# Kernel tuning notes

Hardware: AMD Instinct MI355X
Metric: run time of the kernel (lower is better)

Reference implementation:

```python
"""One inference step (DEPTH layers) of a hybrid decoder with parallel head groups.

Each layer: RMSNorm -> ONE combined input projection whose columns are split into
  retention group  : q, k, v, output gate g   (RET_HEADS heads of width RET_HD)
  short-conv group : B, C, xt                  (CONV_WIDTH channels, CONV_GROUPS channel groups)
Retention (RetNet, multi-scale per-head decay, rotary xPos-style phases, chunkwise
recurrent form, per-head GroupNorm, swish output gate) and the gated short conv
y = B * conv3(C * xt) run side by side on the same normalised input. Their outputs
are concatenated and mapped by ONE output projection, added to the residual; then
RMSNorm -> SwiGLU FFN -> residual. One final RMSNorm.

Inputs:
  x_prompt   (BATCH, SEQ, D_MODEL)          positions 0..SEQ-1, fresh sequences
  x_sample   (DEC_BATCH, DEC_SEQ, D_MODEL)  positions PAST_LEN..PAST_LEN+DEC_SEQ-1
  state_conv (DEPTH, DEC_BATCH, CONV_K-1, CONV_WIDTH)   last 2 conv-input rows
  state_ret  (DEPTH, DEC_BATCH, RET_HEADS, RET_HD, RET_HD) retention state S
  weights with leading DEPTH axis, plus the final norm gain.
Outputs (tuple):
  y_prompt          (BATCH, SEQ, D_MODEL)
  y_sample          (DEC_BATCH, DEC_SEQ, D_MODEL)
  new_conv_prompt   (DEPTH, BATCH, CONV_K-1, CONV_WIDTH)
  new_ret_prompt    (DEPTH, BATCH, RET_HEADS, RET_HD, RET_HD)
  new_conv_sample   (DEPTH, DEC_BATCH, CONV_K-1, CONV_WIDTH)
  new_ret_sample    (DEPTH, DEC_BATCH, RET_HEADS, RET_HD, RET_HD)
"""
import math
import jax, jax.numpy as jnp
from jax import lax
import numpy as np

D_MODEL = 1024
BATCH = 8
SEQ = 2048
DEPTH = 1
DEC_BATCH = 128
DEC_SEQ = 8
PAST_LEN = 16384

MIX_WIDTH = D_MODEL
RET_WIDTH = MIX_WIDTH // 2
RET_HEADS = 4
RET_HD = RET_WIDTH // RET_HEADS
CONV_WIDTH = MIX_WIDTH - RET_WIDTH
CONV_K = 3
RET_CHUNK = 128
ROPE_BASE = 10000.0
D_FF = ((8 * D_MODEL + 3 * 256 - 1) // (3 * 256)) * 256
IN_COLS = 4 * RET_WIDTH + 3 * CONV_WIDTH
NORM_EPS = 1e-6
GN_EPS = 1e-5


def rmsnorm(x, g):
    x32 = x.astype(jnp.float32)
    y = x32 * lax.rsqrt(jnp.mean(x32 * x32, axis=-1, keepdims=True) + NORM_EPS)
    return (y * g.astype(jnp.float32)).astype(x.dtype)


def rotary(t, pos):
    half = t.shape[-1] // 2
    inv = ROPE_BASE ** (-jnp.arange(half, dtype=jnp.float32) / half)
    ang = pos[:, None] * inv[None, :]
    cos = jnp.cos(ang)[None, :, None, :]
    sin = jnp.sin(ang)[None, :, None, :]
    t32 = t.astype(jnp.float32)
    t1, t2 = t32[..., :half], t32[..., half:]
    return jnp.concatenate([t1 * cos - t2 * sin, t1 * sin + t2 * cos], axis=-1)


def retention_chunkwise(q, k, v, state0):
    """Exact retention S_n = gamma S_{n-1} + k_n^T v_n, o_n = q_n S_n, chunkwise.
    q,k,v: (B, L, H, D) float32; state0: (B, H, D, D) float32."""
    B, L, H, D = q.shape
    C = math.gcd(L, RET_CHUNK)
    n = L // C
    log_g = jnp.log1p(-jnp.exp2(-5.0 - jnp.arange(H, dtype=jnp.float32)))
    idx = jnp.arange(C, dtype=jnp.float32)
    diff = idx[:, None] - idx[None, :]
    causal = diff >= 0
    decay = jnp.where(causal[None], jnp.exp(jnp.where(causal, diff, 0.0)[None] * log_g[:, None, None]), 0.0)
    xi = jnp.exp((idx[None, :] + 1.0) * log_g[:, None])
    zeta = jnp.exp((C - 1.0 - idx[None, :]) * log_g[:, None])
    g_chunk = jnp.exp(C * log_g)

    def to_chunks(t):
        return t.reshape(B, n, C, H, D).transpose(1, 0, 3, 2, 4)

    def step(R, xs):
        qc, kc, vc = xs
        scores = jnp.einsum('bhid,bhjd->bhij', qc, kc) * decay[None]
        o = jnp.einsum('bhij,bhjv->bhiv', scores, vc)
        o = o + jnp.einsum('bhid,bhdv->bhiv', qc, R) * xi[None, :, :, None]
        R_new = R * g_chunk[None, :, None, None] + jnp.einsum(
            'bhjd,bhjv->bhdv', kc * zeta[None, :, :, None], vc)
        return R_new, o

    R_fin, o = lax.scan(step, state0, (to_chunks(q), to_chunks(k), to_chunks(v)))
    o = o.transpose(1, 0, 3, 2, 4).reshape(B, L, H, D)
    return o, R_fin


def layer(x, conv_state, ret_state, pos0, norm1_g, w_in, conv_w, ret_gn_g, w_out,
          norm2_g, w_gate, w_up, w_down):
    B, L, _ = x.shape
    h = rmsnorm(x, norm1_g)
    proj = h @ w_in
    splits = np.cumsum([RET_WIDTH] * 4 + [CONV_WIDTH] * 2).tolist()
    q, k, v, g, bg, cg, xt = jnp.split(proj, splits, axis=-1)

    pos = pos0 + jnp.arange(L, dtype=jnp.float32)
    qh = rotary(q.reshape(B, L, RET_HEADS, RET_HD), pos)
    kh = rotary(k.reshape(B, L, RET_HEADS, RET_HD), pos) * (RET_HD ** -0.5)
    vh = v.reshape(B, L, RET_HEADS, RET_HD).astype(jnp.float32)
    o, R_new = retention_chunkwise(qh, kh, vh, ret_state.astype(jnp.float32))
    mu = jnp.mean(o, axis=-1, keepdims=True)
    var = jnp.mean(jnp.square(o - mu), axis=-1, keepdims=True)
    o = ((o - mu) * lax.rsqrt(var + GN_EPS)).reshape(B, L, RET_WIDTH) * ret_gn_g.astype(jnp.float32)
    o_ret = (jax.nn.silu(g.astype(jnp.float32)) * o).astype(x.dtype)

    u = cg * xt
    ext = jnp.concatenate([conv_state.astype(u.dtype), u], axis=1)
    conv_y = sum(conv_w[j] * ext[:, j:j + L] for j in range(CONV_K))
    conv_new = ext[:, L:]
    o_conv = bg * conv_y

    x = x + jnp.concatenate([o_ret, o_conv.astype(x.dtype)], axis=-1) @ w_out

    h2 = rmsnorm(x, norm2_g)
    x = x + (jax.nn.silu(h2 @ w_gate) * (h2 @ w_up)) @ w_down
    return x, conv_new, R_new


def setup_inputs(seed: int = 0) -> dict:
    key = jax.random.key(seed)
    ks = jax.random.split(key, 16)
    f32 = jnp.float32
    nrm = lambda k, s, sc: jax.random.normal(k, s, f32) * sc
    return {
        "x_prompt": nrm(ks[0], (BATCH, SEQ, D_MODEL), 1.0),
        "x_sample": nrm(ks[1], (DEC_BATCH, DEC_SEQ, D_MODEL), 1.0),
        "state_conv": nrm(ks[2], (DEPTH, DEC_BATCH, CONV_K - 1, CONV_WIDTH), 1.0),
        "state_ret": nrm(ks[3], (DEPTH, DEC_BATCH, RET_HEADS, RET_HD, RET_HD), 0.5),
        "norm1_g": 1.0 + nrm(ks[4], (DEPTH, D_MODEL), 0.01),
        "w_in": nrm(ks[5], (DEPTH, D_MODEL, IN_COLS), D_MODEL ** -0.5),
        "conv_w": nrm(ks[6], (DEPTH, CONV_K, CONV_WIDTH), 0.5),
        "ret_gn_g": 1.0 + nrm(ks[7], (DEPTH, RET_WIDTH), 0.01),
        "w_out": nrm(ks[8], (DEPTH, MIX_WIDTH, D_MODEL), MIX_WIDTH ** -0.5),
        "norm2_g": 1.0 + nrm(ks[9], (DEPTH, D_MODEL), 0.01),
        "w_gate": nrm(ks[10], (DEPTH, D_MODEL, D_FF), D_MODEL ** -0.5),
        "w_up": nrm(ks[11], (DEPTH, D_MODEL, D_FF), D_MODEL ** -0.5),
        "w_down": nrm(ks[12], (DEPTH, D_FF, D_MODEL), D_FF ** -0.5),
        "norm_f_g": 1.0 + nrm(ks[13], (D_MODEL,), 0.01),
    }


def reference(x_prompt, x_sample, state_conv, state_ret, norm1_g, w_in, conv_w, ret_gn_g,
              w_out, norm2_g, w_gate, w_up, w_down, norm_f_g):
    hp, hs = x_prompt, x_sample
    cp_list, rp_list, cs_list, rs_list = [], [], [], []
    for l in range(DEPTH):
        params = (norm1_g[l], w_in[l], conv_w[l], ret_gn_g[l], w_out[l],
                  norm2_g[l], w_gate[l], w_up[l], w_down[l])
        conv0 = jnp.zeros((BATCH, CONV_K - 1, CONV_WIDTH), x_prompt.dtype)
        ret0 = jnp.zeros((BATCH, RET_HEADS, RET_HD, RET_HD), jnp.float32)
        hp, cp, rp = layer(hp, conv0, ret0, 0.0, *params)
        hs, cs, rs = layer(hs, state_conv[l], state_ret[l], float(PAST_LEN), *params)
        cp_list.append(cp); rp_list.append(rp); cs_list.append(cs); rs_list.append(rs)
    y_prompt = rmsnorm(hp, norm_f_g)
    y_sample = rmsnorm(hs, norm_f_g)
    new_conv_prompt = jnp.stack(cp_list)
    new_ret_prompt = jnp.stack(rp_list)
    new_conv_sample = jnp.stack(cs_list)
    new_ret_sample = jnp.stack(rs_list)
    return (y_prompt, y_sample, new_conv_prompt, new_ret_prompt, new_conv_sample, new_ret_sample)
```

## Files before the change

### kernel.hip

```cpp
#include <hip/hip_runtime.h>
#include <hip/hip_cooperative_groups.h>
#include <cstdio>
#include <cstdint>
namespace cg = cooperative_groups;
#define MK_N_LAUNCHES 1
namespace pg8 {
#define PG8_LAS __attribute__((address_space(3)))
typedef unsigned short bf16_t;
typedef short bf16x8 __attribute__((ext_vector_type(8)));
typedef float f32x4 __attribute__((ext_vector_type(4)));
typedef unsigned u32x4 __attribute__((ext_vector_type(4)));
constexpr int BM = 256, BK = 64, HALF = 128, HTB = HALF * BK * 2  , STAGE_BYTES = 8 * HTB, NXCD = 8, WGM = 8;

__host__ __device__ __forceinline__ int lds_byte(int r, int c) { const int st = (r >> 4) * 2 + (c >> 5), rr = r & 15, cc = c & 31, ob = rr * 64 + cc * 2; return st * 1024 + (ob ^ (((ob >> 9) & 1) << 5)); }
__host__ __device__ __forceinline__ void stage_rc(int b, int& R, int& C) { const int st = b / 1024, sb = b % 1024, swz = sb ^ (((sb >> 9) & 1) << 5); R = (st >> 1) * 16 + swz / 64; C = (st & 1) * 32 + (swz % 64) / 2; }
__host__ __device__ __forceinline__ int perm32(int rho) { const int n = rho >> 4, i = rho & 15; return 8 * (i >> 2) + 4 * n + (i & 3); }

struct Unit { int pm, pn; };
struct Gemm { const bf16_t* A; const bf16_t* Bt; int M, N, K; };

struct StaticOrder {
    int nM, nN, nwg, G, c;
    __host__ __device__ void init(int M, int N, int G_, int c_) { nM = M / BM; nN = N / BM; nwg = nM * nN; G = G_; c = c_; }
    __host__ __device__ bool next(int i, Unit& u) const {
// ... 294 lines not shown
__device__ __forceinline__ void tr_frags4(unsigned img, unsigned lane, unsigned c, bf16x8 (&f)[4]) {
    const unsigned a0 = img + tr_addr16(lane, c, 0, 0), a1 = img + tr_addr16(lane, c, 0, 1);
    s16x4 r0, r1, r2, r3, r4, r5, r6, r7;
    asm volatile("ds_read_b64_tr_b16 %0, %8\n\t"
                 "ds_read_b64_tr_b16 %1, %9\n\t"
                 "ds_read_b64_tr_b16 %2, %8 offset:8192\n\t"
                 "ds_read_b64_tr_b16 %3, %9 offset:8192\n\t"
                 "ds_read_b64_tr_b16 %4, %8 offset:16384\n\t"
                 "ds_read_b64_tr_b16 %5, %9 offset:16384\n\t"
                 "ds_read_b64_tr_b16 %6, %8 offset:24576\n\t"
                 "ds_read_b64_tr_b16 %7, %9 offset:24576\n\t"
                 "s_waitcnt lgkmcnt(0)"
                 : "=&v"(r0), "=&v"(r1), "=&v"(r2), "=&v"(r3), "=&v"(r4), "=&v"(r5), "=&v"(r6), "=&v"(r7)
                 : "v"(a0), "v"(a1) : "memory");
    f[0] = (bf16x8){r0[0], r0[1], r0[2], r0[3], r1[0], r1[1], r1[2], r1[3]};
    f[1] = (bf16x8){r2[0], r2[1], r2[2], r2[3], r3[0], r3[1], r3[2], r3[3]};
    f[2] = (bf16x8){r4[0], r4[1], r4[2], r4[3], r5[0], r5[1], r5[2], r5[3]};
    f[3] = (bf16x8){r6[0], r6[1], r6[2], r6[3], r7[0], r7[1], r7[2], r7[3]};
}
#define MFMA16(a, b, c) __builtin_amdgcn_mfma_f32_16x16x32_bf16((a), (b), (c), 0, 0, 0)

template <bool SCALE>
__device__ __forceinline__ void stage_tile(LAS unsigned char* img, const bf16* src, size_t pitch, int tid, float zl) {
    v4u v[4];
#pragma unroll
    for (int k = 0; k < 4; ++k) { const int id = tid + 512 * k, row = id >> 4, ch = id & 15; v[k] = *(const v4u*)(src + (size_t)row * pitch + ch * 8); }
#pragma unroll
    for (int k = 0; k < 4; ++k) { const int id = tid + 512 * k, row = id >> 4, ch = id & 15;
        v4u w = v[k];
        if (SCALE) { f32x4 a, b; unpack8(w, a, b); const float z = __builtin_amdgcn_exp2f((float)(127 - row) * zl); w = pack8(a * z, b * z); }
        *(LAS v4u*)(img + off_b(row, ch)) = w; }
}

__device__ __forceinline__ void kv_unit(LAS unsigned char* lds, const bf16* proj, float* kv, int unit, int tid) {
    const int b = unit >> 6, h = (unit >> 4) & 3, c = unit & 15, row0 = b * SEQ + c * 128;
    const int lane = tid & 63, w = __builtin_amdgcn_readfirstlane(tid >> 6), fr = lane & 15, fq = lane >> 4;
    const float l2g = log2_gamma(h);
    LAS unsigned char* Kimg = lds; LAS unsigned char* Vimg = lds + 32768;
    stage_tile<true>(Kimg, proj + (size_t)row0 * PROJW + 512 + h * 128, PROJW, tid, l2g);
    stage_tile<false>(Vimg, proj + (size_t)row0 * PROJW + 1024 + h * 128, PROJW, tid, 0.f);
    __syncthreads();
    bf16x8 aK[4]; tr_frags4((unsigned)(size_t)Kimg, lane, w, aK);
    float* o = kv + (size_t)unit * 16384 + (size_t)(16 * w + 4 * fq) * 128 + fr;
#pragma unroll
    for (int nb = 0; nb < 8; ++nb) {
        bf16x8 bV[4]; tr_frags4((unsigned)(size_t)Vimg, lane, nb, bV);
        f32x4 acc = {0.f, 0.f, 0.f, 0.f};
#pragma unroll
        for (int s = 0; s < 4; ++s) acc = MFMA16(aK[s], bV[s], acc);
#pragma unroll
        for (int e = 0; e < 4; ++e) o[e * 128 + nb * 16] = acc[e];
    }
    __syncthreads();
}

__device__ __forceinline__ void sample_unit(LAS unsigned char* lds, const bf16* proj, const float* state_ret, const float* gn_g, bf16* mix, float* new_ret, int unit, int tid) {
    const int b = unit >> 2, h = unit & 3, row0 = NPROMPT + b * 8;
    const int lane = tid & 63, w = __builtin_amdgcn_readfirstlane(tid >> 6);
    LAS float* qT = (LAS float*)lds;
    LAS float* kzT = qT + 1024;
    LAS float* kT = kzT + 1024;
    LAS float* vs = kT + 1024;
    LAS float* sc = vs + 1024;
    LAS float* po = sc + 64;
    const float l2g = log2_gamma(h);
#pragma unroll
    for (int k2 = 0; k2 < 2; ++k2) {
        const int e = tid + 512 * k2, i = e >> 7, d = e & 127;
        const bf16* base = proj + (size_t)(row0 + i) * PROJW + h * 128 + d;
        const float q = bf2f(base[0]), k = bf2f(base[512]), v = bf2f(base[1024]);
        qT[d * 8 + i] = q; kT[d * 8 + i] = k; kzT[d * 8 + i] = k * __builtin_amdgcn_exp2f((float)(7 - i) * l2g); vs[i * 128 + d] = v;
    }
    __syncthreads();
    if (tid < 64) {
        const int i = tid >> 3, j = tid & 7; float s = 0.f;
        for (int d = 0; d < 128; ++d) s += qT[d * 8 + i] * kT[d * 8 + j];
        sc[i * 8 + j] = (j <= i) ? s * __builtin_amdgcn_exp2f((float)(i - j) * l2g) : 0.f;
    }
    const int v4 = (tid & 31) * 4, dg = tid >> 5;
    f32x4 vv[8], pacc[8];
#pragma unroll
    for (int j = 0; j < 8; ++j) { vv[j] = *(const LAS f32x4*)(vs + j * 128 + v4); pacc[j] = (f32x4){0.f, 0.f, 0.f, 0.f}; }
    const float g8 = __builtin_amdgcn_exp2f(8.0f * l2g);
    const float* Rin = state_ret + (size_t)(b * 4 + h) * 16384 + v4;
    float* Rout = new_ret + (size_t)(b * 4 + h) * 16384 + v4;
    f32x4 rr[8];
#pragma unroll
    for (int dd = 0; dd < 8; ++dd) rr[dd] = *(const f32x4*)(Rin + (size_t)(dg * 8 + dd) * 128);
#pragma unroll
    for (int dd = 0; dd < 8; ++dd) {
        const int d = dg * 8 + dd; const f32x4 r = rr[dd];
        const f32x4 q0 = *(const LAS f32x4*)(qT + d * 8), q1 = *(const LAS f32x4*)(qT + d * 8 + 4);
        const f32x4 z0 = *(const LAS f32x4*)(kzT + d * 8), z1 = *(const LAS f32x4*)(kzT + d * 8 + 4);
        f32x4 rn = r * g8;
#pragma unroll
        for (int i = 0; i < 4; ++i) { pacc[i] += r * q0[i]; pacc[4 + i] += r * q1[i]; rn += vv[i] * z0[i]; rn += vv[4 + i] * z1[i]; }
        *(f32x4*)(Rout + (size_t)d * 128) = rn;
    }
#pragma unroll
    for (int i = 0; i < 8; ++i) {
#pragma unroll
        for (int k = 0; k < 4; ++k) pacc[i][k] += __shfl_xor(pacc[i][k], 32);
        if (lane < 32) *(LAS f32x4*)(po + (w * 8 + i) * 128 + v4) = pacc[i];
    }
    __syncthreads();
    {
        const int i = w, v = lane * 2;
        float o0 = 0.f, o1 = 0.f;
#pragma unroll
        for (int ww = 0; ww < 8; ++ww) { o0 += po[(ww * 8 + i) * 128 + v]; o1 += po[(ww * 8 + i) * 128 + v + 1]; }
        const float xi = __builtin_amdgcn_exp2f((float)(i + 1) * l2g);
        o0 *= xi; o1 *= xi;
#pragma unroll
        for (int j = 0; j < 8; ++j) { const float s = sc[i * 8 + j]; o0 += s * vs[j * 128 + v]; o1 += s * vs[j * 128 + v + 1]; }
        const float mean = wave_sum(o0 + o1) * (1.0f / 128.0f);
        const float d0 = o0 - mean, d1 = o1 - mean;
        const float var = wave_sum(d0 * d0 + d1 * d1) * (1.0f / 128.0f);
        const float rstd = rsqrtf(var + 1e-5f);
        const unsigned gw = *(const unsigned*)(proj + (size_t)(row0 + i) * PROJW + 1536 + h * 128 + v);
        const float y0 = silu_f(bflo(gw)) * (d0 * rstd * gn_g[h * 128 + v]), y1 = silu_f(bfhi(gw)) * (d1 * rstd * gn_g[h * 128 + v + 1]);
        *(unsigned*)(mix + (size_t)(row0 + i) * DM + h * 128 + v) = cvt_pk_bf16(y0, y1);
    }
    __syncthreads();
}

__device__ __forceinline__ void conv_unit(const bf16* proj, const float* state_conv, const float* conv_w, bf16* mix, float* ncp, float* ncs, int unit, int tid) {
    const int cgp = (tid & 63) * 8, w = tid >> 6;
    const f32x4 w0a = *(const f32x4*)(conv_w + cgp), w0b = *(const f32x4*)(conv_w + cgp + 4);
    const f32x4 w1a = *(const f32x4*)(conv_w + 512 + cgp), w1b = *(const f32x4*)(conv_w + 512 + cgp + 4);
    const f32x4 w2a = *(const f32x4*)(conv_w + 1024 + cgp), w2b = *(const f32x4*)(conv_w + 1024 + cgp + 4);
#pragma unroll
    for (int rr = 0; rr < 4; ++rr) {
        const int m = unit * 32 + w + 8 * rr;
        const bool samp = m >= NPROMPT;
        const int l = samp ? (m & 7) : (m & (SEQ - 1)), bb = samp ? ((m - NPROMPT) >> 3) : (m >> 11);
        const bf16* pr = proj + (size_t)m * PROJW + cgp;
        f32x4 u2a, u2b, ga, gb, u1a, u1b, u0a, u0b;
        unpack8(*(const v4u*)(pr + 2560), u2a, u2b);
        unpack8(*(const v4u*)(pr + 2048), ga, gb);
        const f32x4 zero = {0.f, 0.f, 0.f, 0.f};
        if (l >= 1) unpack8(*(const v4u*)(pr + 2560 - PROJW), u1a, u1b);
        else if (samp) { const float* s = state_conv + (size_t)(bb * 2 + 1) * 512 + cgp; u1a = *(const f32x4*)s; u1b = *(const f32x4*)(s + 4); }
        else { u1a = zero; u1b = zero; }
        if (l >= 2) unpack8(*(const v4u*)(pr + 2560 - 2 * PROJW), u0a, u0b);
        else if (samp) { const float* s = state_conv + (size_t)(bb * 2 + l) * 512 + cgp; u0a = *(const f32x4*)s; u0b = *(const f32x4*)(s + 4); }
        else { u0a = zero; u0b = zero; }
        const f32x4 ya = w0a * u0a + w1a * u1a + w2a * u2a, yb = w0b * u0b + w1b * u1b + w2b * u2b;
        *(v4u*)(mix + (size_t)m * DM + 512 + cgp) = pack8(ga * ya, gb * yb);
        const int L = samp ? 8 : SEQ;
        if (l >= L - 2) { float* d = (samp ? ncs : ncp) + (size_t)(bb * 2 + (l - (L - 2))) * 512 + cgp; *(f32x4*)d = u2a; *(f32x4*)(d + 4) = u2b; }
    }
}

__device__ __forceinline__ void ro_unit(LAS unsigned char* lds, const bf16* proj, const bf16* rs, const float* gn_g, bf16* mix, int unit, int tid) {
    const int b = unit >> 6, h = (unit >> 4) & 3, c = unit & 15, row0 = b * SEQ + c * 128;
    const int lane = tid & 63, w = __builtin_amdgcn_readfirstlane(tid >> 6), fr = lane & 15, fq = lane >> 4;
    const float l2g = log2_gamma(h);
    LAS unsigned char* Qimg = lds; LAS unsigned char* Kimg = lds + 32768; LAS unsigned char* Vimg = lds + 65536; LAS unsigned char* Rimg = lds + 98304;
    const bf16* pb = proj + (size_t)row0 * PROJW + h * 128;
    stage_tile<false>(Qimg, pb, PROJW, tid, 0.f);
    stage_tile<false>(Kimg, pb + 512, PROJW, tid, 0.f);
    stage_tile<false>(Vimg, pb + 1024, PROJW, tid, 0.f);
    stage_tile<false>(Rimg, rs + (size_t)unit * 16384, 128, tid, 0.f);
    __syncthreads();
    bf16x8 aQ[4];
#pragma unroll
    for (int s = 0; s < 4; ++s) aQ[s] = *(const LAS bf16x8*)(Qimg + row_addr16(lane, w, s));
    f32x4 accI[8], accO[8];
#pragma unroll
    for (int nb = 0; nb < 8; ++nb) {
        bf16x8 bR[4]; tr_frags4((unsigned)(size_t)Rimg, lane, nb, bR);
        f32x4 a = {0.f, 0.f, 0.f, 0.f};
#pragma unroll
        for (int s = 0; s < 4; ++s) a = MFMA16(aQ[s], bR[s], a);
        accI[nb] = a;
    }
    const int il = 16 * w + fr;
#pragma unroll
    for (int jb = 0; jb < 8; ++jb) {
        v2u pw = {0u, 0u};
        if (jb <= w) {
            f32x4 a = {0.f, 0.f, 0.f, 0.f};
#pragma unroll
            for (int s = 0; s < 4; ++s) { const bf16x8 kf = *(const LAS bf16x8*)(Kimg + row_addr16(lane, jb, s)); a = MFMA16(kf, aQ[s], a); }
            float p[4];
#pragma unroll
            for (int e = 0; e < 4; ++e) { const int dlt = il - (16 * jb + 4 * fq + e); p[e] = dlt >= 0 ? a[e] * __builtin_amdgcn_exp2f((float)dlt * l2g) : 0.f; }
            pw.x = cvt_pk_bf16(p[0], p[1]); pw.y = cvt_pk_bf16(p[2], p[3]);
        }
        *(LAS v2u*)(Qimg + off_b(il, 2 * jb + (fq >> 1)) + 8 * (fq & 1)) = pw;
    }
    bf16x8 aP[4];
#pragma unroll
    for (int s = 0; s < 4; ++s) aP[s] = *(const LAS bf16x8*)(Qimg + row_addr16(lane, w, s));
#pragma unroll
    for (int nb = 0; nb < 8; ++nb) {
        bf16x8 bV[4]; tr_frags4((unsigned)(size_t)Vimg, lane, nb, bV);
        f32x4 a = {0.f, 0.f, 0.f, 0.f};
#pragma unroll
        for (int s = 0; s < 4; ++s) a = MFMA16(aP[s], bV[s], a);
        accO[nb] = a;
    }
    float gg[8];
#pragma unroll
    for (int nb = 0; nb < 8; ++nb) gg[nb] = gn_g[h * 128 + nb * 16 + fr];
#pragma unroll
    for (int e = 0; e < 4; ++e) {
        const float xi = __builtin_amdgcn_exp2f((float)(16 * w + 4 * fq + e + 1) * l2g);
        float o[8], s = 0.f;
#pragma unroll
        for (int nb = 0; nb < 8; ++nb) { o[nb] = accO[nb][e] + xi * accI[nb][e]; s += o[nb]; }
        s += __shfl_xor(s, 1); s += __shfl_xor(s, 2); s += __shfl_xor(s, 4); s += __shfl_xor(s, 8);
        const float mean = s * (1.0f / 128.0f); float q = 0.f;
#pragma unroll
        for (int nb = 0; nb < 8; ++nb) { o[nb] -= mean; q += o[nb] * o[nb]; }
        q += __shfl_xor(q, 1); q += __shfl_xor(q, 2); q += __shfl_xor(q, 4); q += __shfl_xor(q, 8);
        const float rstd = rsqrtf(q * (1.0f / 128.0f) + 1e-5f);
        const unsigned ro = 16 * w + 4 * fq + e;
#pragma unroll
        for (int nb = 0; nb < 8; ++nb)
            *(LAS unsigned short*)(Qimg + off_b(ro, 2 * nb + (fr >> 3)) + 2 * (fr & 7)) = (unsigned short)(cvt_pk_bf16(o[nb] * rstd * gg[nb], 0.f) & 0xffffu);
    }
#pragma unroll
    for (int k = 0; k < 4; ++k) {
        const int id = lane + 64 * k, r = id >> 4, ch = id & 15;
        const v4u ov = *(const LAS v4u*)(Qimg + off_b(16 * w + r, ch));
        const size_t grow = (size_t)(row0 + 16 * w + r);
        const v4u gv = *(const v4u*)(proj + grow * PROJW + 1536 + h * 128 + ch * 8);
        f32x4 oa, ob, ga, gb; unpack8(ov, oa, ob); unpack8(gv, ga, gb);
        const f32x4 ya = {silu_f(ga[0]) * oa[0], silu_f(ga[1]) * oa[1], silu_f(ga[2]) * oa[2], silu_f(ga[3]) * oa[3]};
        const f32x4 yb = {silu_f(gb[0]) * ob[0], silu_f(gb[1]) * ob[1], silu_f(gb[2]) * ob[2], silu_f(gb[3]) * ob[3]};
        *(v4u*)(mix + grow * DM + h * 128 + ch * 8) = pack8(ya, yb);
    }
    __syncthreads();
}

#define RLX_AGENT __ATOMIC_RELAXED, __HIP_MEMORY_SCOPE_AGENT
#define XB_TMO      128
#define XB_XCNT(j)  (256  + 64 * (j))
#define XB_XSUB(j)  (1280 + 64 * (j))
#define XB_XGEN(j)  (2304 + 64 * (j))
#define XB_TOP      3328
#define XB_TOPGEN   3392
#define XCD_BAR_WORDS 3456
#define XB_SPIN_CAP (1u << 18)

__device__ __forceinline__ unsigned xb_ld(unsigned* p)              { return __hip_atomic_load(p, __ATOMIC_RELAXED, __HIP_MEMORY_SCOPE_AGENT); }
__device__ __forceinline__ unsigned xb_add(unsigned* p, unsigned v) { return __hip_atomic_fetch_add(p, v, __ATOMIC_RELAXED, __HIP_MEMORY_SCOPE_AGENT); }
__device__ __forceinline__ unsigned xb_xcc_id() { return (unsigned)__builtin_amdgcn_s_getreg((3 << 11) | 20) & 0xFu; }
#define XB_SPIN(cond, bar) do { unsigned _sp = 0; while (cond) { __builtin_amdgcn_s_sleep(1); \
    if ((++_sp & 255u) == 0u) { if (xb_ld(&(bar)[XB_TMO])) break; if (_sp > XB_SPIN_CAP) { atomicAdd(&(bar)[XB_TMO], 1u); break; } } } } while (0)

struct XcdBarrier {
    unsigned* bar; unsigned x;
    volatile LAS unsigned* st;
};

__device__ __forceinline__ XcdBarrier xcd_barrier_post(unsigned* bar, volatile LAS unsigned* st) {
    XcdBarrier b; b.bar = bar; b.x = xb_xcc_id(); b.st = st;
    if (threadIdx.x == 0) (void)xb_add(&bar[XB_XCNT(b.x)], 1u);
    return b;
}
__device__ __forceinline__ void xcd_barrier_complete(unsigned* bar, unsigned x, unsigned& nloc, unsigned& nx) {
    const unsigned G = gridDim.x * gridDim.y * gridDim.z;
    unsigned sum, cnt, mine, sp = 0u;
    for (;;) {
        sum = 0u; cnt = 0u; mine = 0u;
#pragma unroll
        for (unsigned j = 0; j < 16; ++j) { const unsigned c = xb_ld(&bar[XB_XCNT(j)]); sum += c; cnt += (c > 0u) ? 1u : 0u; mine = (j == x) ? c : mine; }
        if (sum == G) break;
        __builtin_amdgcn_s_sleep(1);
        if ((++sp & 255u) == 0u) { if (xb_ld(&bar[XB_TMO])) break; if (sp > XB_SPIN_CAP) { atomicAdd(&bar[XB_TMO], 1u); break; } }
    }
    nloc = mine > 0u ? mine : 1u; nx = cnt > 0u ? cnt : 1u;
}

__device__ __forceinline__ void xcd_barrier(const XcdBarrier& b) {
    asm volatile("s_waitcnt vmcnt(0)" ::: "memory");
    __syncthreads();
    if (threadIdx.x == 0) {
        unsigned* bar = b.bar;
        __builtin_amdgcn_s_waitcnt(0);
        unsigned nloc = b.st[0], nx = b.st[1];
        if (nloc == 0u) { xcd_barrier_complete(bar, b.x, nloc, nx); b.st[0] = nloc; b.st[1] = nx; }
        const unsigned old = xb_add(&bar[XB_XSUB(b.x)], 1u);
        const unsigned gen = old / nloc;
        if (old + 1u == (gen + 1u) * nloc) {
            __builtin_amdgcn_fence(__ATOMIC_RELEASE, "agent");
            asm volatile("s_waitcnt vmcnt(0)" ::: "memory");
            const unsigned og = xb_add(&bar[XB_TOP], 1u);
            const unsigned tg = og / nx;
            if (og + 1u == (tg + 1u) * nx) xb_add(&bar[XB_TOPGEN], 1u);
            else XB_SPIN(xb_ld(&bar[XB_TOPGEN]) == tg, bar);
            __builtin_amdgcn_fence(__ATOMIC_ACQUIRE, "agent");
            xb_add(&bar[XB_XGEN(b.x)], 1u);
            asm volatile("s_waitcnt vmcnt(0)" ::: "memory");
        } else {
            XB_SPIN(xb_ld(&bar[XB_XGEN(b.x)]) == gen, bar);
            __builtin_amdgcn_fence(__ATOMIC_ACQUIRE, "agent");
            asm volatile("s_waitcnt vmcnt(0)" ::: "memory");
        }
    }
    __syncthreads();
}

template <int MODE>
__device__ __forceinline__ void small_gemm_unit(LAS unsigned char* lds, const bf16* A, const bf16* Bt, const int K, const int row0, const int col0,
                                                const float* xs, float* io, bf16* h2, const float* g2, float* ss2, int tid) {
    const int lane = tid & 63, w = __builtin_amdgcn_readfirstlane(tid >> 6), fr = lane & 15, fq = lane >> 4;
    const int nks = K >> 5;
    f32x4 acc[2][8];
#pragma unroll
    for (int mb = 0; mb < 2; ++mb)
#pragma unroll
        for (int nb = 0; nb < 8; ++nb) acc[mb][nb] = (f32x4){0.f, 0.f, 0.f, 0.f};
    const bf16* ap = A + (size_t)(row0 + fr) * K + 8 * fq + 32 * w;
    const bf16* bp = Bt + (size_t)(col0 + fr) * K + 8 * fq + 32 * w;
    bf16x8 a[2], b[8];
#pragma unroll
    for (int mb = 0; mb < 2; ++mb) a[mb] = *(const bf16x8*)(ap + (size_t)mb * 16 * K);
#pragma unroll
    for (int nb = 0; nb < 8; ++nb) b[nb] = *(const bf16x8*)(bp + (size_t)nb * 16 * K);
    for (int s = w; s < nks; s += 8) {
        const bool more = (s + 8) < nks;
        bf16x8 an[2], bn[8];
        ap += 256; bp += 256;
        if (more) {
#pragma unroll
            for (int mb = 0; mb < 2; ++mb) an[mb] = *(const bf16x8*)(ap + (size_t)mb * 16 * K);
#pragma unroll
            for (int nb = 0; nb < 8; ++nb) bn[nb] = *(const bf16x8*)(bp + (size_t)nb * 16 * K);
        }
#pragma unroll
        for (int mb = 0; mb < 2; ++mb)
#pragma unroll
            for (int nb = 0; nb < 8; ++nb) acc[mb][nb] = MFMA16(b[nb], a[mb], acc[mb][nb]);
        if (more) {
#pragma unroll
            for (int mb = 0; mb < 2; ++mb) a[mb] = an[mb];
#pragma unroll
            for (int nb = 0; nb < 8; ++nb) b[nb] = bn[nb];
        }
    }
    constexpr int PST = 132;
    LAS float* part = (LAS float*)lds + w * (32 * PST);
#pragma unroll
    for (int mb = 0; mb < 2; ++mb)
#pragma unroll
        for (int nb = 0; nb < 8; ++nb) *(LAS f32x4*)(part + (16 * mb + fr) * PST + 16 * nb + 4 * fq) = acc[mb][nb];
    __syncthreads();
    const int r = tid >> 4, c8 = (tid & 15) * 8;
    f32x4 s0 = {0.f, 0.f, 0.f, 0.f}, s1 = {0.f, 0.f, 0.f, 0.f};
#pragma unroll
    for (int ww = 0; ww < 8; ++ww) { const LAS float* p = (const LAS float*)lds + ww * (32 * PST) + r * PST + c8; s0 += *(const LAS f32x4*)p; s1 += *(const LAS f32x4*)(p + 4); }
    const int row = row0 + r, col = col0 + c8;
    float* o = io + (size_t)row * DM + col;
    if (MODE == 0) {
        const float* xr = xs + (size_t)(row - NPROMPT) * DM + col;
        const f32x4 v0 = s0 + *(const f32x4*)xr, v1 = s1 + *(const f32x4*)(xr + 4);
        *(f32x4*)o = v0; *(f32x4*)(o + 4) = v1;
        float ss = (v0[0] * v0[0] + v0[1] * v0[1]) + (v0[2] * v0[2] + v0[3] * v0[3]) + (v1[0] * v1[0] + v1[1] * v1[1]) + (v1[2] * v1[2] + v1[3] * v1[3]);
        const f32x4 g0 = *(const f32x4*)(g2 + col), g1 = *(const f32x4*)(g2 + col + 4);
        *(v4u*)(h2 + (size_t)row * DM + col) = pack8(v0 * g0, v1 * g1);
        ss += __shfl_xor(ss, 1); ss += __shfl_xor(ss, 2); ss += __shfl_xor(ss, 4); ss += __shfl_xor(ss, 8);
        if ((tid & 15) == 0) { float* sp = ss2 + (size_t)row * 16 + 2 * (col0 >> 7); sp[0] = ss; sp[1] = 0.f; }
    } else {
        const f32x4 v0 = s0 + *(const f32x4*)o, v1 = s1 + *(const f32x4*)(o + 4);
        *(f32x4*)o = v0; *(f32x4*)(o + 4) = v1;
    }
    __syncthreads();
}

__device__ __forceinline__ void p0_transpose_item(const float* W, int K, int N, bf16* WT, int k0, int n0, int dst_row0, LAS float* scr, int lane) {
#pragma unroll 8
    for (int i = 0; i < 32; ++i) { const int kk = 2 * i + (lane >> 5); scr[kk * 33 + (lane & 31)] = W[(size_t)(k0 + kk) * N + n0 + (lane & 31)]; }
    LDS_WAIT(); asm volatile("" ::: "memory");
    const int c = lane & 7;
#pragma unroll
    for (int j = 0; j < 4; ++j) { const int n = (lane >> 3) + 8 * j; const LAS float* s = scr + (8 * c) * 33 + n;
        v4u o; o.x = cvt_pk_bf16(s[0 * 33], s[1 * 33]); o.y = cvt_pk_bf16(s[2 * 33], s[3 * 33]); o.z = cvt_pk_bf16(s[4 * 33], s[5 * 33]); o.w = cvt_pk_bf16(s[6 * 33], s[7 * 33]);
        *(v4u*)(WT + (size_t)(dst_row0 + n) * K + k0 + 8 * c) = o; }
    LDS_WAIT(); asm volatile("" ::: "memory");
}
__device__ __forceinline__ int win_dst(int s) {
    if (s < 1024) { const int sec = s >> 9, hh = (s & 511) >> 7, dpos = s & 127; return (sec * 2 + (hh >> 1)) * 256 + (dpos >> 6) * 128 + (hh & 1) * 64 + (dpos & 63); }
    if (s < 2560) return s;
    if (s < 3072) { const int i = s - 2560; return (10 + (i >> 7)) * 256 + (i & 127); }
    const int i = s - 3072; return (10 + (i >> 7)) * 256 + 128 + (i & 127);
}

struct Args { const float* in[14]; float* out; unsigned char* ws; int lo, hi; };

__global__ void __launch_bounds__(NWAVES * 64, 2) mk_fwd(Args a) {
    extern __shared__ __attribute__((aligned(16))) unsigned char lds_raw[];
    LAS unsigned char* lds = (LAS unsigned char*)lds_raw;
    const int tid = threadIdx.x, lane = tid & 63, wave = __builtin_amdgcn_readfirstlane(tid >> 6);
    const int G = gridDim.x, bx = blockIdx.x;
    const int lo = a.lo, hi = a.hi;
    const float *x_prompt = a.in[0], *x_sample = a.in[1], *state_conv = a.in[2], *state_ret = a.in[3], *norm1_g = a.in[4], *w_in = a.in[5], *conv_w = a.in[6],
                *ret_gn_g = a.in[7], *w_out = a.in[8], *norm2_g = a.in[9], *w_gate = a.in[10], *w_up = a.in[11], *w_down = a.in[12], *norm_f_g = a.in[13];
    unsigned char* ws = a.ws; float* out = a.out;
    bf16* Wt_in = (bf16*)(ws + WS_WIN); bf16* Wt_out = (bf16*)(ws + WS_WOUT); bf16* Wt_gu = (bf16*)(ws + WS_WGU); bf16* Wt_dn = (bf16*)(ws + WS_WDN);
    float* CS = (float*)(ws + WS_CS); float* SS2 = (float*)(ws + WS_SS2);
    bf16* XN = (bf16*)(ws + WS_XN); bf16* PROJ = (bf16*)(ws + WS_PROJ); bf16* ACT = (bf16*)(ws + WS_PROJ);
    float* KV = (float*)(ws + WS_KV); bf16* RS = (bf16*)(ws + WS_RS); bf16* MIX = (bf16*)(ws + WS_MIX);
#define IN(k) (lo <= (k) && (k) < hi)
    XcdBarrier bar; bar.bar = (unsigned*)(ws + WS_CTL); bar.x = 0; bar.st = nullptr;
    if (hi - lo > 1) {
        volatile LAS unsigned* misc = (volatile LAS unsigned*)(lds + MISC_OFF);
        if (tid < 32) misc[tid] = 0u;
        __syncthreads();
        bar = xcd_barrier_post((unsigned*)(ws + WS_CTL), misc + 8);
    }
#define SEAM(k) do { if (IN(k) && IN((k) + 1)) { xcd_barrier(bar); } } while (0)

    if (IN(0)) {
        LAS float* scr = (LAS float*)(lds + wave * 16384);
        const int gw = bx * NWAVES + wave, NGW = G * NWAVES;
        constexpr int I_IN = 16 * (NIN / 32), I_OUT = 16 * 32, I_G = 16 * (FF / 32), I_DN = (FF / 64) * 32;
        constexpr int NITEMS = I_IN + I_OUT + 2 * I_G + I_DN;
        for (int it = gw; it < NITEMS; it += NGW) {
            int r = it;
            if (r < I_IN) { const int kb = r / (NIN / 32), nb = r % (NIN / 32); p0_transpose_item(w_in, DM, NIN, Wt_in, 64 * kb, 32 * nb, win_dst(32 * nb), scr, lane); continue; } r -= I_IN;
            if (r < I_OUT) { const int kb = r / 32, nb = r % 32; p0_transpose_item(w_out, DM, DM, Wt_out, 64 * kb, 32 * nb, 32 * nb, scr, lane); continue; } r -= I_OUT;
            if (r < I_G) { const int kb = r / (FF / 32), nb = r % (FF / 32), s = 32 * nb; p0_transpose_item(w_gate, DM, FF, Wt_gu, 64 * kb, s, (s >> 7) * 256 + (s & 127), scr, lane); continue; } r -= I_G;
            if (r < I_G) { const int kb = r / (FF / 32), nb = r % (FF / 32), s = 32 * nb; p0_transpose_item(w_up, DM, FF, Wt_gu, 64 * kb, s, (s >> 7) * 256 + 128 + (s & 127), scr, lane); continue; } r -= I_G;
            { const int kb = r / 32, nb = r % 32; p0_transpose_item(w_down, FF, DM, Wt_dn, 64 * kb, 32 * nb, 32 * nb, scr, lane); }
        }
        for (int m = gw; m < M; m += NGW) {
            const float* xrow = m < NPROMPT ? x_prompt + (size_t)m * DM : x_sample + (size_t)(m - NPROMPT) * DM;
            const f32x4* xr = (const f32x4*)xrow + lane; f32x4 v[4]; float s = 0.f;
#pragma unroll
            for (int j = 0; j < 4; ++j) { v[j] = xr[64 * j]; s += (v[j][0] * v[j][0] + v[j][1] * v[j][1]) + (v[j][2] * v[j][2] + v[j][3] * v[j][3]); }
            const float r = rsqrtf(wave_sum(s) * (1.0f / DM) + 1e-6f);
            v2u* o8 = (v2u*)(XN + (size_t)m * DM) + lane;
#pragma unroll
            for (int j = 0; j < 4; ++j) { const f32x4 g = ((const f32x4*)norm1_g)[lane + 64 * j]; const f32x4 y = v[j] * r * g; v2u wv; wv.x = cvt_pk_bf16(y[0], y[1]); wv.y = cvt_pk_bf16(y[2], y[3]); o8[64 * j] = wv; }
        }
        for (int e = bx * 512 + tid; e < (SEQ + 8) * 64; e += G * 512) {
            const int p = e >> 6, i = e & 63;
            const double pos = p < SEQ ? (double)p : (double)(16384 + (p - SEQ));
            const double inv = exp2(-(double)i * (13.287712379549449 / 64.0));
            const double rev = pos * inv * 0.15915494309189535;
            const float fr_ = (float)(rev - floor(rev));
            CS[(size_t)p * 128 + i] = __builtin_amdgcn_cosf(fr_); CS[(size_t)p * 128 + 64 + i] = __builtin_amdgcn_sinf(fr_);
        }
    }
    SEAM(0);
    if (IN(1)) {
        pg8::Gemm g{XN, Wt_in, M, NIN, DM}; pg8::StaticOrder S; S.init(M, NIN, G, bx);
        EpiInProj E{PROJ, CS};
        pg8::gemm_phase<EpiInProj, pg8::StaticOrder, true, true>(lds, g, S, E);
    }
    SEAM(1);
    if (IN(2)) {
        for (int it = bx; it < 512; it += G) kv_unit(lds, PROJ, KV, it, tid);
        for (int it = bx; it < 512; it += G) sample_unit(lds, PROJ, state_ret, ret_gn_g, MIX, out + OUT_NRS, it, tid);
        for (int it = bx; it < M / 32; it += G) conv_unit(PROJ, state_conv, conv_w, MIX, out + OUT_NCP, out + OUT_NCS, it, tid);
    }
    SEAM(2);
    if (IN(3)) {
        for (int e4 = bx * 512 + tid; e4 < 32 * 4096; e4 += G * 512) {
            const int bh = e4 >> 12, dv = (e4 & 4095) * 4, h = bh & 3;
            const float g128 = __builtin_amdgcn_exp2f(128.0f * log2_gamma(h));
            const float* kvp = KV + (size_t)bh * 16 * 16384 + dv; bf16* rp = RS + (size_t)bh * 16 * 16384 + dv;
            f32x4 kvv[16];
#pragma unroll
            for (int c = 0; c < 16; ++c) kvv[c] = *(const f32x4*)(kvp + (size_t)c * 16384);
            f32x4 r = {0.f, 0.f, 0.f, 0.f};
#pragma unroll
            for (int c = 0; c < 16; ++c) { v2u wv; wv.x = cvt_pk_bf16(r[0], r[1]); wv.y = cvt_pk_bf16(r[2], r[3]); *(v2u*)(rp + (size_t)c * 16384) = wv; r = r * g128 + kvv[c]; }
            *(f32x4*)(out + OUT_NRP + (size_t)bh * 16384 + dv) = r;
        }
    }
    SEAM(3);
    if (IN(4)) {
        for (int it = bx; it < 512; it += G) ro_unit(lds, PROJ, RS, ret_gn_g, MIX, it, tid);
    }
    SEAM(4);
    if (IN(5)) {
        pg8::Gemm g{MIX, Wt_out, NPROMPT, DM, DM}; pg8::StaticOrder S; S.init(NPROMPT, DM, G, bx);
        EpiOut E{x_prompt, x_sample, out + OUT_Y, XN, norm2_g, SS2};
        pg8::gemm_phase<EpiOut, pg8::StaticOrder, true, true>(lds, g, S, E);
        for (int it = bx; it < 256; it += G) small_gemm_unit<0>(lds, MIX, Wt_out, DM, NPROMPT + (it >> 3) * 32, (it & 7) * 128, x_sample, out + OUT_Y, XN, norm2_g, SS2, tid);
    }
    SEAM(5);
    if (IN(6)) {
        pg8::Gemm g{XN, Wt_gu, M, NGU, DM}; pg8::StaticOrder S; S.init(M, NGU, G, bx);
        EpiGU E{SS2, ACT};
        pg8::gemm_phase<EpiGU, pg8::StaticOrder, true, true>(lds, g, S, E);
    }
    SEAM(6);
    if (IN(7)) {
        pg8::Gemm g{ACT, Wt_dn, NPROMPT, DM, FF}; pg8::StaticOrder S; S.init(NPROMPT, DM, G, bx);
        EpiDown E{out + OUT_Y};
        pg8::gemm_phase<EpiDown, pg8::StaticOrder, true, true>(lds, g, S, E);
        for (int it = bx; it < 256; it += G) small_gemm_unit<1>(lds, ACT, Wt_dn, FF, NPROMPT + (it >> 3) * 32, (it & 7) * 128, nullptr, out + OUT_Y, nullptr, nullptr, nullptr, tid);
    }
    SEAM(7);
    if (IN(8)) {
        const int gw = bx * NWAVES + wave, NGW = G * NWAVES;
        for (int m = gw; m < M; m += NGW) {
            f32x4* xr = (f32x4*)(out + OUT_Y + (size_t)m * DM) + lane; f32x4 v[4]; float s = 0.f;
#pragma unroll
            for (int j = 0; j < 4; ++j) { v[j] = xr[64 * j]; s += (v[j][0] * v[j][0] + v[j][1] * v[j][1]) + (v[j][2] * v[j][2] + v[j][3] * v[j][3]); }
            const float r = rsqrtf(wave_sum(s) * (1.0f / DM) + 1e-6f);
#pragma unroll
            for (int j = 0; j < 4; ++j) { const f32x4 g = ((const f32x4*)norm_f_g)[lane + 64 * j]; xr[64 * j] = v[j] * r * g; }
        }
    }
#undef IN
#undef SEAM
}

extern "C" void kernel_launch(void* const* d_in, const int* in_sizes, int n_in, void* d_out, int out_size, void* d_ws, size_t ws_size, hipStream_t stream) {
    static int grid = 0;
    if (grid == 0) {
        if (n_in != 14 || ws_size < WS_END) { fprintf(stderr, "kernel_launch: unexpected n_in %d / ws_size %zu\n", n_in, ws_size); grid = -1; return; }
        int dev = 0, cus = 0, per_cu = 0;
        if (hipGetDevice(&dev) != hipSuccess || hipDeviceGetAttribute(&cus, hipDeviceAttributeMultiprocessorCount, dev) != hipSuccess) { grid = -1; return; }
        if (hipFuncSetAttribute((const void*)mk_fwd, hipFuncAttributeMaxDynamicSharedMemorySize, LDS_BYTES) != hipSuccess) { fprintf(stderr, "kernel_launch: hipFuncSetAttribute failed\n"); grid = -1; return; }
        if (hipOccupancyMaxActiveBlocksPerMultiprocessor(&per_cu, (const void*)mk_fwd, NWAVES * 64, LDS_BYTES) != hipSuccess || per_cu < 1) { fprintf(stderr, "kernel_launch: occupancy query gave %d\n", per_cu); (void)hipGetLastError(); per_cu = 1; }
        grid = cus * per_cu;
    }
    if (grid < 0) return;
    if (hipMemsetAsync((char*)d_ws + WS_CTL, 0, CTL_BYTES, stream) != hipSuccess) { fprintf(stderr, "kernel_launch: memset failed\n"); return; }
    Args a{};
    for (int i = 0; i < 14; ++i) a.in[i] = (const float*)d_in[i];
    a.out = (float*)d_out; a.ws = (unsigned char*)d_ws;
#if MK_N_LAUNCHES == 1
    a.lo = 0; a.hi = NPHASE;
    void* args[] = {&a};
    hipError_t e = hipLaunchCooperativeKernel((const void*)mk_fwd, dim3(grid), dim3(NWAVES * 64), args, LDS_BYTES, stream);
    if (e != hipSuccess) fprintf(stderr, "kernel_launch: cooperative launch failed: %s (grid %d)\n", hipGetErrorString(e), grid);
#else
#ifdef MK_PROBE_SEQ
    const int seq[] = MK_PROBE_SEQ;
    for (int p : seq) {
#else
    for (int p = 0; p < NPHASE; ++p) {
#endif
        a.lo = p; a.hi = p + 1;
        hipLaunchKernelGGL(mk_fwd, dim3(grid), dim3(NWAVES * 64), LDS_BYTES, stream, a);
    }
#endif
}
```

Measured before the change: 657.6 us.

## Pipeline retention chunk phase with register prefetch and fused accumulation

Restructures the intra-chunk retention output phase into a persistent loop that prefetches the next unit's K, V, R and Q tiles into registers while computing the current one. Q fragments and the gate values are read straight from global memory instead of going through LDS. The decay-masked QK scores are kept in registers as MFMA A-operands rather than round-tripped through LDS. The cross-chunk term is folded into the PV accumulator, and PV MFMAs for fully masked blocks are skipped. A new transposed-read helper and a per-wave staging buffer are added, at the cost of higher register pressure.

Result: no change. 655.9 us (-0.3%).

```diff
diff --git a/kernel.hip b/kernel.hip
--- a/kernel.hip
+++ b/kernel.hip
@@ -470,87 +470,129 @@
     }
 }
 
-__device__ __forceinline__ void ro_unit(LAS unsigned char* lds, const bf16* proj, const bf16* rs, const float* gn_g, bf16* mix, int unit, int tid) {
-    const int b = unit >> 6, h = (unit >> 4) & 3, c = unit & 15, row0 = b * SEQ + c * 128;
+__device__ __forceinline__ unsigned tr_addr16p(unsigned lane, unsigned c, unsigned t) {
+    const unsigned g = lane >> 4, q = (lane & 15u) >> 2, p = lane & 3u;
+    return off_b(16u * t + 4u * g + q, 2u * c + (p >> 1)) + 8u * (p & 1u);
+}
+__device__ __forceinline__ void tr_frags4p(unsigned img, unsigned lane, unsigned c, bf16x8 (&f)[4]) {
+    const unsigned a0 = img + tr_addr16p(lane, c, 0), a1 = img + tr_addr16p(lane, c, 1);
+    s16x4 r0, r1, r2, r3, r4, r5, r6, r7;
+    asm volatile("ds_read_b64_tr_b16 %0, %8\n\t"
+                 "ds_read_b64_tr_b16 %1, %9\n\t"
+                 "ds_read_b64_tr_b16 %2, %8 offset:8192\n\t"
+                 "ds_read_b64_tr_b16 %3, %9 offset:8192\n\t"
+                 "ds_read_b64_tr_b16 %4, %8 offset:16384\n\t"
+                 "ds_read_b64_tr_b16 %5, %9 offset:16384\n\t"
+                 "ds_read_b64_tr_b16 %6, %8 offset:24576\n\t"
+                 "ds_read_b64_tr_b16 %7, %9 offset:24576\n\t"
+                 "s_waitcnt lgkmcnt(0)"
+                 : "=&v"(r0), "=&v"(r1), "=&v"(r2), "=&v"(r3), "=&v"(r4), "=&v"(r5), "=&v"(r6), "=&v"(r7)
+                 : "v"(a0), "v"(a1) : "memory");
+    f[0] = (bf16x8){r0[0], r0[1], r0[2], r0[3], r1[0], r1[1], r1[2], r1[3]};
+    f[1] = (bf16x8){r2[0], r2[1], r2[2], r2[3], r3[0], r3[1], r3[2], r3[3]};
+    f[2] = (bf16x8){r4[0], r4[1], r4[2], r4[3], r5[0], r5[1], r5[2], r5[3]};
+    f[3] = (bf16x8){r6[0], r6[1], r6[2], r6[3], r7[0], r7[1], r7[2], r7[3]};
+}
+__device__ __forceinline__ void ro_phase(LAS unsigned char* lds, const bf16* proj, const bf16* rs, const float* gn_g, bf16* mix, int bx, int G, int tid) {
     const int lane = tid & 63, w = __builtin_amdgcn_readfirstlane(tid >> 6), fr = lane & 15, fq = lane >> 4;
-    const float l2g = log2_gamma(h);
-    LAS unsigned char* Qimg = lds; LAS unsigned char* Kimg = lds + 32768; LAS unsigned char* Vimg = lds + 65536; LAS unsigned char* Rimg = lds + 98304;
-    const bf16* pb = proj + (size_t)row0 * PROJW + h * 128;
-    stage_tile<false>(Qimg, pb, PROJW, tid, 0.f);
-    stage_tile<false>(Kimg, pb + 512, PROJW, tid, 0.f);
-    stage_tile<false>(Vimg, pb + 1024, PROJW, tid, 0.f);
-    stage_tile<false>(Rimg, rs + (size_t)unit * 16384, 128, tid, 0.f);
-    __syncthreads();
-    bf16x8 aQ[4];
-#pragma unroll
-    for (int s = 0; s < 4; ++s) aQ[s] = *(const LAS bf16x8*)(Qimg + row_addr16(lane, w, s));
-    f32x4 accI[8], accO[8];
-#pragma unroll
-    for (int nb = 0; nb < 8; ++nb) {
-        bf16x8 bR[4]; tr_frags4((unsigned)(size_t)Rimg, lane, nb, bR);
-        f32x4 a = {0.f, 0.f, 0.f, 0.f};
-#pragma unroll
-        for (int s = 0; s < 4; ++s) a = MFMA16(aQ[s], bR[s], a);
-        accI[nb] = a;
-    }
-    const int il = 16 * w + fr;
-#pragma unroll
-    for (int jb = 0; jb < 8; ++jb) {
-        v2u pw = {0u, 0u};
-        if (jb <= w) {
+    LAS unsigned char* Kimg = lds; LAS unsigned char* Vimg = lds + 32768; LAS unsigned char* Rimg = lds + 65536; LAS unsigned char* Stg = lds + 98304 + w * 4096;
+    v4u pk[4], pv[4], pr[4]; bf16x8 pq[4];
+#define RO_LOAD(unit) do { const int b_ = (unit) >> 6, h_ = ((unit) >> 4) & 3, c_ = (unit) & 15, row0_ = b_ * SEQ + c_ * 128; const bf16* pb_ = proj + (size_t)row0_ * PROJW + h_ * 128; \
+        _Pragma("unroll") for (int k = 0; k < 4; ++k) { const int id = tid + 512 * k, row = id >> 4, ch = id & 15; const bf16* p_ = pb_ + (size_t)row * PROJW + ch * 8; \
+            pk[k] = *(const v4u*)(p_ + 512); pv[k] = *(const v4u*)(p_ + 1024); pr[k] = *(const v4u*)(rs + (size_t)(unit) * 16384 + row * 128 + ch * 8); } \
+        _Pragma("unroll") for (int s = 0; s < 4; ++s) pq[s] = *(const bf16x8*)(pb_ + (size_t)(16 * w + fr) * PROJW + 32 * s + 8 * fq); } while (0)
+    int it = bx;
+    if (it < 512) RO_LOAD(it);
+    const int tid_o = tid, lane_o = lane;
+    for (; it < 512; it += G) {
+        int tid = tid_o, lane = lane_o;
+        asm volatile("" : "+v"(tid), "+v"(lane));
+        const int fr = lane & 15, fq = lane >> 4;
+        const int b = it >> 6, h = (it >> 4) & 3, c = it & 15, row0 = b * SEQ + c * 128;
+        const float l2g = log2_gamma(h);
+#pragma unroll
+        for (int k = 0; k < 4; ++k) { const int id = tid + 512 * k, row = id >> 4, ch = id & 15; const unsigned o = off_b(row, ch);
+            *(LAS v4u*)(Kimg + o) = pk[k]; *(LAS v4u*)(Vimg + o) = pv[k]; *(LAS v4u*)(Rimg + o) = pr[k]; }
+        bf16x8 aQ[4]; v4u gv[4];
+#pragma unroll
+        for (int s = 0; s < 4; ++s) aQ[s] = pq[s];
+#pragma unroll
+        for (int k = 0; k < 4; ++k) { const int id = lane + 64 * k, r = id >> 4, ch = id & 15; gv[k] = *(const v4u*)(proj + (size_t)(row0 + 16 * w + r) * PROJW + 1536 + h * 128 + ch * 8); }
+        float gg[8];
+#pragma unroll
+        for (int nb = 0; nb < 8; ++nb) gg[nb] = gn_g[h * 128 + nb * 16 + fr];
+        __syncthreads();
+        f32x4 accO[8];
+        f32x4 xi4;
+#pragma unroll
+        for (int e = 0; e < 4; ++e) xi4[e] = __builtin_amdgcn_exp2f((float)(16 * w + 4 * fq + e + 1) * l2g);
+#pragma unroll
+        for (int nb = 0; nb < 8; ++nb) {
+            bf16x8 bR[4]; tr_frags4((unsigned)(size_t)Rimg, lane, nb, bR);
             f32x4 a = {0.f, 0.f, 0.f, 0.f};
 #pragma unroll
-            for (int s = 0; s < 4; ++s) { const bf16x8 kf = *(const LAS bf16x8*)(Kimg + row_addr16(lane, jb, s)); a = MFMA16(kf, aQ[s], a); }
-            float p[4];
-#pragma unroll
-            for (int e = 0; e < 4; ++e) { const int dlt = il - (16 * jb + 4 * fq + e); p[e] = dlt >= 0 ? a[e] * __builtin_amdgcn_exp2f((float)dlt * l2g) : 0.f; }
-            pw.x = cvt_pk_bf16(p[0], p[1]); pw.y = cvt_pk_bf16(p[2], p[3]);
-        }
-        *(LAS v2u*)(Qimg + off_b(il, 2 * jb + (fq >> 1)) + 8 * (fq & 1)) = pw;
-    }
-    bf16x8 aP[4];
-#pragma unroll
-    for (int s = 0; s < 4; ++s) aP[s] = *(const LAS bf16x8*)(Qimg + row_addr16(lane, w, s));
-#pragma unroll
-    for (int nb = 0; nb < 8; ++nb) {
-        bf16x8 bV[4]; tr_frags4((unsigned)(size_t)Vimg, lane, nb, bV);
-        f32x4 a = {0.f, 0.f, 0.f, 0.f};
-#pragma unroll
-        for (int s = 0; s < 4; ++s) a = MFMA16(aP[s], bV[s], a);
-        accO[nb] = a;
-    }
-    float gg[8];
-#pragma unroll
-    for (int nb = 0; nb < 8; ++nb) gg[nb] = gn_g[h * 128 + nb * 16 + fr];
-#pragma unroll
-    for (int e = 0; e < 4; ++e) {
-        const float xi = __builtin_amdgcn_exp2f((float)(16 * w + 4 * fq + e + 1) * l2g);
-        float o[8], s = 0.f;
-#pragma unroll
-        for (int nb = 0; nb < 8; ++nb) { o[nb] = accO[nb][e] + xi * accI[nb][e]; s += o[nb]; }
-        s += __shfl_xor(s, 1); s += __shfl_xor(s, 2); s += __shfl_xor(s, 4); s += __shfl_xor(s, 8);
-        const float mean = s * (1.0f / 128.0f); float q = 0.f;
-#pragma unroll
-        for (int nb = 0; nb < 8; ++nb) { o[nb] -= mean; q += o[nb] * o[nb]; }
-        q += __shfl_xor(q, 1); q += __shfl_xor(q, 2); q += __shfl_xor(q, 4); q += __shfl_xor(q, 8);
-        const float rstd = rsqrtf(q * (1.0f / 128.0f) + 1e-5f);
-        const unsigned ro = 16 * w + 4 * fq + e;
-#pragma unroll
-        for (int nb = 0; nb < 8; ++nb)
-            *(LAS unsigned short*)(Qimg + off_b(ro, 2 * nb + (fr >> 3)) + 2 * (fr & 7)) = (unsigned short)(cvt_pk_bf16(o[nb] * rstd * gg[nb], 0.f) & 0xffffu);
-    }
-#pragma unroll
-    for (int k = 0; k < 4; ++k) {
-        const int id = lane + 64 * k, r = id >> 4, ch = id & 15;
-        const v4u ov = *(const LAS v4u*)(Qimg + off_b(16 * w + r, ch));
-        const size_t grow = (size_t)(row0 + 16 * w + r);
-        const v4u gv = *(const v4u*)(proj + grow * PROJW + 1536 + h * 128 + ch * 8);
-        f32x4 oa, ob, ga, gb; unpack8(ov, oa, ob); unpack8(gv, ga, gb);
-        const f32x4 ya = {silu_f(ga[0]) * oa[0], silu_f(ga[1]) * oa[1], silu_f(ga[2]) * oa[2], silu_f(ga[3]) * oa[3]};
-        const f32x4 yb = {silu_f(gb[0]) * ob[0], silu_f(gb[1]) * ob[1], silu_f(gb[2]) * ob[2], silu_f(gb[3]) * ob[3]};
-        *(v4u*)(mix + grow * DM + h * 128 + ch * 8) = pack8(ya, yb);
-    }
-    __syncthreads();
+            for (int s = 0; s < 4; ++s) a = MFMA16(aQ[s], bR[s], a);
+            accO[nb] = a * xi4;
+        }
+        const int il = 16 * w + fr;
+        bf16x8 aP[4];
+#pragma unroll
+        for (int s = 0; s < 4; ++s) {
+            v4u pw = {0u, 0u, 0u, 0u};
+#pragma unroll
+            for (int hf = 0; hf < 2; ++hf) {
+                const int jb = 2 * s + hf;
+                if (jb <= w) {
+                    f32x4 a = {0.f, 0.f, 0.f, 0.f};
+#pragma unroll
+                    for (int s2 = 0; s2 < 4; ++s2) { const bf16x8 kf = *(const LAS bf16x8*)(Kimg + row_addr16(lane, jb, s2)); a = MFMA16(kf, aQ[s2], a); }
+                    float p[4];
+#pragma unroll
+                    for (int e = 0; e < 4; ++e) { const int dlt = il - (16 * jb + 4 * fq + e); p[e] = dlt >= 0 ? a[e] * __builtin_amdgcn_exp2f((float)dlt * l2g) : 0.f; }
+                    if (hf == 0) { pw.x = cvt_pk_bf16(p[0], p[1]); pw.y = cvt_pk_bf16(p[2], p[3]); } else { pw.z = cvt_pk_bf16(p[0], p[1]); pw.w = cvt_pk_bf16(p[2], p[3]); }
+                }
+            }
+            aP[s] = __builtin_bit_cast(bf16x8, pw);
+        }
+        __builtin_amdgcn_sched_barrier(0);
+        if (it + G < 512) RO_LOAD(it + G);
+        __builtin_amdgcn_sched_barrier(0);
+#pragma unroll
+        for (int nb = 0; nb < 8; ++nb) {
+            bf16x8 bV[4]; tr_frags4p((unsigned)(size_t)Vimg, lane, nb, bV);
+            f32x4 a = accO[nb];
+#pragma unroll
+            for (int s = 0; s < 4; ++s) if (2 * s <= w) a = MFMA16(aP[s], bV[s], a);
+            accO[nb] = a;
+        }
+#pragma unroll
+        for (int e = 0; e < 4; ++e) {
+            float o[8], sm = 0.f;
+#pragma unroll
+            for (int nb = 0; nb < 8; ++nb) { o[nb] = accO[nb][e]; sm += o[nb]; }
+            sm += __shfl_xor(sm, 1); sm += __shfl_xor(sm, 2); sm += __shfl_xor(sm, 4); sm += __shfl_xor(sm, 8);
+            const float mean = sm * (1.0f / 128.0f); float q = 0.f;
+#pragma unroll
+            for (int nb = 0; nb < 8; ++nb) { o[nb] -= mean; q += o[nb] * o[nb]; }
+            q += __shfl_xor(q, 1); q += __shfl_xor(q, 2); q += __shfl_xor(q, 4); q += __shfl_xor(q, 8);
+            const float rstd = rsqrtf(q * (1.0f / 128.0f) + 1e-5f);
+            const unsigned ro = 4 * fq + e;
+#pragma unroll
+            for (int nb = 0; nb < 8; ++nb)
+                *(LAS unsigned short*)(Stg + off_b(ro, 2 * nb + (fr >> 3)) + 2 * (fr & 7)) = (unsigned short)(cvt_pk_bf16(o[nb] * rstd * gg[nb], 0.f) & 0xffffu);
+        }
+#pragma unroll
+        for (int k = 0; k < 4; ++k) {
+            const int id = lane + 64 * k, r = id >> 4, ch = id & 15;
+            const v4u ov = *(const LAS v4u*)(Stg + off_b(r, ch));
+            f32x4 oa, ob, ga, gb; unpack8(ov, oa, ob); unpack8(gv[k], ga, gb);
+            const f32x4 ya = {silu_f(ga[0]) * oa[0], silu_f(ga[1]) * oa[1], silu_f(ga[2]) * oa[2], silu_f(ga[3]) * oa[3]};
+            const f32x4 yb = {silu_f(gb[0]) * ob[0], silu_f(gb[1]) * ob[1], silu_f(gb[2]) * ob[2], silu_f(gb[3]) * ob[3]};
+            *(v4u*)(mix + (size_t)(row0 + 16 * w + r) * DM + h * 128 + ch * 8) = pack8(ya, yb);
+        }
+        __syncthreads();
+    }
+#undef RO_LOAD
 }
 
 #define RLX_AGENT __ATOMIC_RELAXED, __HIP_MEMORY_SCOPE_AGENT
@@ -793,7 +835,7 @@
     }
     SEAM(3);
     if (IN(4)) {
-        for (int it = bx; it < 512; it += G) ro_unit(lds, PROJ, RS, ret_gn_g, MIX, it, tid);
+        ro_phase(lds, PROJ, RS, ret_gn_g, MIX, bx, G, tid);
     }
     SEAM(4);
     if (IN(5)) {
```
